# Kernel optimization log

Hardware: AMD Instinct MI355X
Metric: run time of the kernel (lower is better)

Reference implementation:

```python
"""YOCO-style hybrid decoder trunk: causal multi-scale pooling layers followed by differential-attention layers that all read one shared K/V.

Inputs: x (BATCH, SEQ, D_MODEL) float32 plus all learned parameters (see setup_inputs).
Output: (BATCH, SEQ, D_MODEL).
Layers 0..N_A-1: x += PoolMixer(RMSNorm(x)); x += SqReLU-MLP(RMSNorm(x)).
After layer N_A-1, one K/V (differential key pairs + values) is projected from RMSNorm(x).
Layers N_A..DEPTH-1: x += DiffAttn(RMSNorm(x); shared K/V, T5 relative bias); x += SqReLU-MLP(RMSNorm(x)).
"""
import math
import jax, jax.numpy as jnp
from jax import lax

D_MODEL = 1024
BATCH = 8
SEQ = 2048
DEPTH = 4

N_A = DEPTH // 2
N_B = DEPTH - N_A
POOL_WINDOWS = (2, 4, 8, 16)
N_GROUPS = len(POOL_WINDOWS)
GROUP_DIM = D_MODEL // N_GROUPS
N_HEADS = 8
HEAD_DIM = D_MODEL // (2 * N_HEADS)
V_DIM = 2 * HEAD_DIM
QK_WIDTH = N_HEADS * 2 * HEAD_DIM
V_WIDTH = N_HEADS * V_DIM
D_FF = 4 * D_MODEL
N_BUCKETS = 32
MAX_DISTANCE = 128
Q_BLOCK = 128
EPS = 1e-6


def _rmsnorm(x, g):
    xf = x.astype(jnp.float32)
    y = xf * lax.rsqrt(jnp.mean(xf * xf, axis=-1, keepdims=True) + EPS)
    return (y * g.astype(jnp.float32)).astype(x.dtype)


def _t5_bucket(rel):
    n = jnp.maximum(rel, 0)
    max_exact = N_BUCKETS // 2
    is_small = n < max_exact
    nf = jnp.maximum(n, 1).astype(jnp.float32)
    large = max_exact + (jnp.log(nf / max_exact) / math.log(MAX_DISTANCE / max_exact)
                         * (N_BUCKETS - max_exact)).astype(jnp.int32)
    large = jnp.minimum(large, N_BUCKETS - 1)
    return jnp.where(is_small, n, large)


def _pool_mixer(h, pool_w, pool_scale):
    b, s, _ = h.shape
    hg = h.reshape(b, s, N_GROUPS, GROUP_DIM).astype(jnp.float32)
    c = jnp.cumsum(hg, axis=1)
    c = jnp.concatenate([jnp.zeros((b, 1, N_GROUPS, GROUP_DIM), jnp.float32), c], axis=1)
    t = jnp.arange(s)
    outs = []
    for g, w in enumerate(POOL_WINDOWS):
        lo = jnp.maximum(t + 1 - w, 0)
        win_sum = c[:, 1:, g] - c[:, lo, g]
        cnt = (t + 1 - lo).astype(jnp.float32)
        outs.append(win_sum / cnt[None, :, None])
    pooled = jnp.stack(outs, axis=2)
    m = (pooled - hg).astype(h.dtype)
    y = jnp.einsum('bsgc,gcd->bsgd', m, pool_w).reshape(b, s, D_MODEL)
    return y * pool_scale


def _mlp(h, w_in, w_out):
    a = jnp.square(jax.nn.relu(h @ w_in))
    return a @ w_out


def _diff_attn(h, k, v, w_q, q_norm, lam_q1, lam_k1, lam_q2, lam_k2, subln, w_o, rel_bias, lambda_init):
    b, s, _ = h.shape
    q = (h @ w_q).reshape(b, s, N_HEADS, 2, HEAD_DIM)
    q = _rmsnorm(q, q_norm) * (HEAD_DIM ** -0.5)
    lam = (jnp.exp(jnp.sum(lam_q1.astype(jnp.float32) * lam_k1.astype(jnp.float32)))
           - jnp.exp(jnp.sum(lam_q2.astype(jnp.float32) * lam_k2.astype(jnp.float32)))
           + lambda_init)
    nb = s // Q_BLOCK
    qb = q.reshape(b, nb, Q_BLOCK, N_HEADS, 2, HEAD_DIM).transpose(1, 0, 2, 3, 4, 5)
    kpos = jnp.arange(s)

    def block(args):
        i, qi = args
        qpos = i * Q_BLOCK + jnp.arange(Q_BLOCK)
        rel = qpos[:, None] - kpos[None, :]
        bias = rel_bias[_t5_bucket(rel)].astype(jnp.float32).transpose(2, 0, 1)
        sc = jnp.einsum('bqhcd,bkhcd->bhcqk', qi, k).astype(jnp.float32)
        sc = sc + bias[None, :, None]
        sc = jnp.where((rel >= 0)[None, None, None], sc, -jnp.inf)
        p = jax.nn.softmax(sc, axis=-1)
        a = p[:, :, 0] - lam * p[:, :, 1]
        return jnp.einsum('bhqk,bkhe->bqhe', a.astype(v.dtype), v)

    o = lax.map(block, (jnp.arange(nb), qb))
    o = o.transpose(1, 0, 2, 3, 4).reshape(b, s, N_HEADS, V_DIM)
    o = _rmsnorm(o, subln) * (1.0 - lambda_init)
    return o.reshape(b, s, V_WIDTH) @ w_o


def setup_inputs(seed: int = 0) -> dict:
    key = jax.random.key(seed)
    ks = jax.random.split(key, 24)
    f = jnp.float32
    nrm = lambda k, shape, sc: jax.random.normal(k, shape, f) * sc
    return {
        "x": nrm(ks[0], (BATCH, SEQ, D_MODEL), 1.0),
        "norm_mix": 1.0 + nrm(ks[1], (DEPTH, D_MODEL), 0.05),
        "norm_mlp": 1.0 + nrm(ks[2], (DEPTH, D_MODEL), 0.05),
        "pool_w": nrm(ks[3], (N_A, N_GROUPS, GROUP_DIM, GROUP_DIM), GROUP_DIM ** -0.5),
        "pool_scale": 1.0 + nrm(ks[4], (N_A, D_MODEL), 0.05),
        "kv_norm": 1.0 + nrm(ks[5], (D_MODEL,), 0.05),
        "w_kv": nrm(ks[6], (D_MODEL, QK_WIDTH + V_WIDTH), D_MODEL ** -0.5),
        "k_norm": 1.0 + nrm(ks[7], (HEAD_DIM,), 0.05),
        "rel_bias": nrm(ks[8], (N_BUCKETS, N_HEADS), 0.5),
        "w_q": nrm(ks[9], (N_B, D_MODEL, QK_WIDTH), D_MODEL ** -0.5),
        "q_norm": 1.0 + nrm(ks[10], (N_B, HEAD_DIM), 0.05),
        "lam_q1": nrm(ks[11], (N_B, HEAD_DIM), 0.1),
        "lam_k1": nrm(ks[12], (N_B, HEAD_DIM), 0.1),
        "lam_q2": nrm(ks[13], (N_B, HEAD_DIM), 0.1),
        "lam_k2": nrm(ks[14], (N_B, HEAD_DIM), 0.1),
        "subln": 1.0 + nrm(ks[15], (N_B, V_DIM), 0.05),
        "w_o": nrm(ks[16], (N_B, V_WIDTH, D_MODEL), V_WIDTH ** -0.5),
        "w_mlp_in": nrm(ks[17], (DEPTH, D_MODEL, D_FF), D_MODEL ** -0.5),
        "w_mlp_out": nrm(ks[18], (DEPTH, D_FF, D_MODEL), D_FF ** -0.5),
    }


def reference(x, norm_mix, norm_mlp, pool_w, pool_scale, kv_norm, w_kv, k_norm, rel_bias,
              w_q, q_norm, lam_q1, lam_k1, lam_q2, lam_k2, subln, w_o, w_mlp_in, w_mlp_out):
    b, s, _ = x.shape
    k_sh = None
    v_sh = None
    for l in range(DEPTH):
        h = _rmsnorm(x, norm_mix[l])
        if l < N_A:
            x = x + _pool_mixer(h, pool_w[l], pool_scale[l])
        else:
            j = l - N_A
            lambda_init = 0.8 - 0.6 * math.exp(-0.3 * l)
            x = x + _diff_attn(h, k_sh, v_sh, w_q[j], q_norm[j], lam_q1[j], lam_k1[j],
                               lam_q2[j], lam_k2[j], subln[j], w_o[j], rel_bias, lambda_init)
        x = x + _mlp(_rmsnorm(x, norm_mlp[l]), w_mlp_in[l], w_mlp_out[l])
        if l == N_A - 1:
            kv = _rmsnorm(x, kv_norm) @ w_kv
            k_sh = _rmsnorm(kv[..., :QK_WIDTH].reshape(b, s, N_HEADS, 2, HEAD_DIM), k_norm)
            v_sh = kv[..., QK_WIDTH:].reshape(b, s, N_HEADS, V_DIM)
    return x
```

## Files before the change

### kernel.hip

```cpp
#include <hip/hip_runtime.h>
#include <cstdint>
#include <cmath>
#include <cstdio>

typedef unsigned short bf16;
constexpr int BATCH = 8, SEQ = 2048, DM = 1024, M = BATCH * SEQ, FF = 4096, NH = 8, HD = 64, VD = 128;
constexpr float EPS = 1e-6f;
constexpr float LOG2E = 1.4426950408889634f;

__device__ __forceinline__ unsigned f2bf(float f) { unsigned u = __float_as_uint(f); return (u + 0x7fffu + ((u >> 16) & 1u)) >> 16; }
__device__ __forceinline__ float bf2f(unsigned h) { return __uint_as_float(h << 16); }
__device__ __forceinline__ unsigned pk2(float lo, float hi) { return f2bf(lo) | (f2bf(hi) << 16); }

constexpr size_t MiB = 1u << 20;
constexpr size_t WS_CTL = 0, CTL_ZERO_BYTES = 64 * 1024;
constexpr size_t WS_SSQ = MiB / 2, WS_SSQ2 = 3 * MiB / 4;
constexpr size_t WS_WIN = 1 * MiB;
constexpr size_t WS_WOUT = 9 * MiB;
constexpr size_t WS_WQKV = 17 * MiB;
constexpr size_t WS_WQ1 = 23 * MiB;
constexpr size_t WS_WO = 25 * MiB;
constexpr size_t WS_POOL = 29 * MiB;
constexpr size_t WS_XB = 32 * MiB;
constexpr size_t WS_K = 64 * MiB, WS_V = 96 * MiB;
constexpr size_t WS_A = 128 * MiB;
constexpr size_t WS_Q = 128 * MiB, WS_O = 132 * MiB, WS_MB = 192 * MiB;
constexpr size_t Q8_BGAP = 14 * MiB;
constexpr size_t QO_BGAP = 6 * MiB;
constexpr int CW_BAR = 4096;

__device__ __forceinline__ float row_rstd(const float* ssq, int row) { return rsqrtf((ssq[row] + ssq[M + row] + ssq[2 * M + row] + ssq[3 * M + row]) * (1.f / DM) + EPS); }
__device__ __forceinline__ float wave_max(float v) { for (int o = 1; o < 64; o <<= 1) v = fmaxf(v, __shfl_xor(v, o)); return v; }
__device__ __forceinline__ float wave_sum(float v) { for (int o = 1; o < 64; o <<= 1) v += __shfl_xor(v, o); return v; }
__device__ __forceinline__ int t5_bucket(int rel) {
    if (rel < 16) return rel;
    int l = 16 + (int)(logf((float)rel / 16.f) / logf(8.f) * 16.f);
    return l < 31 ? l : 31;
}
namespace pg8 {
#define PG8_LAS __attribute__((address_space(3)))
typedef unsigned short bf16_t;
typedef short bf16x8 __attribute__((ext_vector_type(8)));
typedef float f32x4 __attribute__((ext_vector_type(4)));
typedef unsigned u32x4 __attribute__((ext_vector_type(4)));
constexpr int BM = 256, BK = 64, HALF = 128, HTB = HALF * BK * 2  , STAGE_BYTES = 8 * HTB, NXCD = 8, WGM = 8;

__host__ __device__ __forceinline__ int lds_byte(int r, int c) { const int st = (r >> 4) * 2 + (c >> 5), rr = r & 15, cc = c & 31, ob = rr * 64 + cc * 2; return st * 1024 + (ob ^ (((ob >> 9) & 1) << 5)); }
__host__ __device__ __forceinline__ void stage_rc(int b, int& R, int& C) { const int st = b / 1024, sb = b % 1024, swz = sb ^ (((sb >> 9) & 1) << 5); R = (st >> 1) * 16 + swz / 64; C = (st & 1) * 32 + (swz % 64) / 2; }
__host__ __device__ __forceinline__ int perm32(int rho) { const int n = rho >> 4, i = rho & 15; return 8 * (i >> 2) + 4 * n + (i & 3); }

struct Unit { int pm, pn; };
struct Gemm { const bf16_t* A; const bf16_t* Bt; int M, N, K; size_t a_grp, a_bat; };

struct StaticOrder {
    int nM, nN, nwg, G, c;
    __host__ __device__ __forceinline__ void init(int M, int N, int G_, int c_) { nM = M / BM; nN = N / BM; nwg = nM * nN; G = G_; c = c_; }
    __host__ __device__ __forceinline__ bool next(int i, Unit& u) const {
        const long L = (long)i * G + c; if (L >= nwg) return false;
        int wgid = (int)L; { const int q = nwg / NXCD, r = nwg % NXCD, xcd = wgid % NXCD, off = wgid / NXCD; wgid = (xcd < r ? xcd * (q + 1) : r * (q + 1) + (xcd - r) * q) + off; }
        const int nig = WGM * nN, gid = wgid / nig, fm = gid * WGM, gsz = (nM - fm) < WGM ? (nM - fm) : WGM;
        u.pm = fm + ((wgid % nig) % gsz); u.pn = (wgid % nig) / gsz; return true;
    }
    __device__ __forceinline__ void a_ready(const Unit&) const {}
    __device__ __forceinline__ void done(const Unit&) const {}
};

__device__ __forceinline__ unsigned cvt_pk_bf16(float lo, float hi) { unsigned r; asm volatile("v_cvt_pk_bf16_f32 %0, %1, %2" : "=v"(r) : "v"(lo), "v"(hi)); return r; }
__device__ __forceinline__ float rstd_of(const float* ssq, int row) { return rsqrtf((ssq[row] + ssq[::M + row] + ssq[2 * ::M + row] + ssq[3 * ::M + row]) * (1.f / ::DM) + ::EPS); }

struct EpiMlpIn {
    static constexpr bool PERM = true, AFTER_DRAIN = false, HEADPERM = false;
    bf16_t* O;
    __device__ __forceinline__ void operator()(const f32x4 (&acc)[2][2][4][2], const Unit& u, int wr, int wc, int fr, int fq) const {
        const int row0 = u.pm * BM + wr * 64 + fr, col0 = u.pn * BM + wc * 32 + 8 * fq;
#pragma unroll
        for (int ai = 0; ai < 2; ++ai)
#pragma unroll
            for (int m = 0; m < 4; ++m) { const int row = row0 + ai * HALF + m * 16; bf16_t* rowp = O + (size_t)row * ::FF + col0;
#pragma unroll
                for (int bj = 0; bj < 2; ++bj) { f32x4 v0 = acc[ai][bj][m][0], v1 = acc[ai][bj][m][1];
#pragma unroll
                    for (int e = 0; e < 4; ++e) { v0[e] = fmaxf(v0[e] * __builtin_fabsf(v0[e]), 0.f); v1[e] = fmaxf(v1[e] * __builtin_fabsf(v1[e]), 0.f); }
                    u32x4 w; w.x = cvt_pk_bf16(v0[0], v0[1]); w.y = cvt_pk_bf16(v0[2], v0[3]); w.z = cvt_pk_bf16(v1[0], v1[1]); w.w = cvt_pk_bf16(v1[2], v1[3]);
                    *(u32x4*)(rowp + bj * HALF) = w; } }
    }
};

struct EpiQKV {
    static constexpr bool PERM = true, AFTER_DRAIN = false, HEADPERM = true;
    unsigned char* q; unsigned char* k; bf16_t* v; const float* ssq; const float* qn; const float* kn; int part0; const float* ssq_old; const float* colmax;
    __device__ __forceinline__ void operator()(const f32x4 (&acc)[2][2][4][2], const Unit& u, int wr, int wc, int fr, int fq) const {
        const int part = part0 + (u.pn >> 2), seg = (u.pn & 3) * 4 + wc;
        bf16_t* dst = v + seg * 64 + 8 * fq; unsigned char* dst8 = (part == 0 ? q + (size_t)(u.pm >> 3) * ::Q8_BGAP : k) + seg * 64 + 8 * fq;
        const float* gw = part == 0 ? qn : kn; const float gs = part == 0 ? ::LOG2E : 1.f;
        const int row0 = u.pm * BM + wr * 64 + fr;
        const float sc0 = colmax[u.pn * 8 + wc * 2] * (1.f / 127.f), sc1 = colmax[u.pn * 8 + wc * 2 + 1] * (1.f / 127.f);
        float rs[2][4];
#pragma unroll
        for (int ai = 0; ai < 2; ++ai)
#pragma unroll
            for (int m = 0; m < 4; ++m) rs[ai][m] = rstd_of(ssq, row0 + ai * HALF + m * 16) * (8.f / 127.f) / rstd_of(ssq_old, row0 + ai * HALF + m * 16);
#pragma unroll
        for (int ai = 0; ai < 2; ++ai)
#pragma unroll
            for (int m = 0; m < 4; ++m) { const int row = row0 + ai * HALF + m * 16; const float r = rs[ai][m];
                f32x4 x[2][2]; float s = 0.f;
#pragma unroll
                for (int bj = 0; bj < 2; ++bj)
#pragma unroll
                    for (int n = 0; n < 2; ++n) { typedef int v4i_ __attribute__((ext_vector_type(4))); const v4i_ ai_ = __builtin_bit_cast(v4i_, acc[ai][bj][m][n]);
                        x[bj][n] = (f32x4){(float)ai_[0], (float)ai_[1], (float)ai_[2], (float)ai_[3]} * (r * (bj ? sc1 : sc0)); const f32x4 t = x[bj][n] * x[bj][n]; s += (t[0] + t[1]) + (t[2] + t[3]); }
                s += __shfl_xor(s, 16); s += __shfl_xor(s, 32);
                const float hr = part < 2 ? rsqrtf(s * (1.f / 64.f) + ::EPS) : 1.f;
#pragma unroll
                for (int bj = 0; bj < 2; ++bj) { const f32x4 one_ = {1.f, 1.f, 1.f, 1.f};
                    const f32x4 w0 = part < 2 ? *(const f32x4*)(gw + 32 * bj + 8 * fq) * gs : one_, w1 = part < 2 ? *(const f32x4*)(gw + 32 * bj + 8 * fq + 4) * gs : one_;
                    const f32x4 y0 = x[bj][0] * hr * w0, y1 = x[bj][1] * hr * w1;
                    if (part < 2) { int lo = __builtin_amdgcn_cvt_pk_fp8_f32(y0[0], y0[1], 0, false); lo = __builtin_amdgcn_cvt_pk_fp8_f32(y0[2], y0[3], lo, true);
                        int hi = __builtin_amdgcn_cvt_pk_fp8_f32(y1[0], y1[1], 0, false); hi = __builtin_amdgcn_cvt_pk_fp8_f32(y1[2], y1[3], hi, true);
                        typedef int i32x2_ __attribute__((ext_vector_type(2))); *(i32x2_*)(dst8 + (size_t)row * 1024 + 32 * bj) = (i32x2_){lo, hi}; }
                    else { u32x4 o; o.x = cvt_pk_bf16(y0[0], y0[1]); o.y = cvt_pk_bf16(y0[2], y0[3]); o.z = cvt_pk_bf16(y1[0], y1[1]); o.w = cvt_pk_bf16(y1[2], y1[3]);
                        *(u32x4*)(dst + (size_t)row * ::DM + 32 * bj) = o; } } }
    }
};

struct EpiResid {
    static constexpr bool PERM = true, AFTER_DRAIN = true, HEADPERM = false;
    const float* xin_f32; float* xout_f32; bf16_t* xb; const float* scale; float* ssq; const float* rsq_in; unsigned char* xq = nullptr;
    __device__ __forceinline__ void fused(f32x4 (&acc)[2][2][4][2], const Unit& u, int wr, int wc, int fr, int fq, PG8_LAS unsigned char* lds, int wid, int lane) const {
        PG8_LAS float* P = (PG8_LAS float*)lds;
        const int col0 = u.pn * BM + wc * 32 + 8 * fq;
        if (rsq_in) {
#pragma unroll
            for (int ai = 0; ai < 2; ++ai)
#pragma unroll
                for (int m = 0; m < 4; ++m) { const float r = rstd_of(rsq_in, u.pm * BM + ai * HALF + wr * 64 + m * 16 + fr), r2 = r * r;
#pragma unroll
                    for (int bj = 0; bj < 2; ++bj)
#pragma unroll
                        for (int n = 0; n < 2; ++n) acc[ai][bj][m][n] *= r2; }
        }
        if (scale) {
#pragma unroll
            for (int bj = 0; bj < 2; ++bj)
#pragma unroll
                for (int n = 0; n < 2; ++n) { const f32x4 sv = *(const f32x4*)(scale + col0 + bj * HALF + n * 4);
#pragma unroll
                    for (int ai = 0; ai < 2; ++ai)
#pragma unroll
                        for (int m = 0; m < 4; ++m) acc[ai][bj][m][n] *= sv; }
        }
#pragma unroll
        for (int ai = 0; ai < 2; ++ai) {
            u32x4 xr[4][2]; f32x4 xf[4][2][2];
            if (xin_f32) {
#pragma unroll
                for (int m = 0; m < 4; ++m)
#pragma unroll
                    for (int bj = 0; bj < 2; ++bj) { const float* p = xin_f32 + (size_t)(u.pm * BM + ai * HALF + wr * 64 + m * 16 + fr) * ::DM + col0 + bj * HALF; xf[m][bj][0] = *(const f32x4*)p; xf[m][bj][1] = *(const f32x4*)(p + 4); }
            } else {
#pragma unroll
                for (int m = 0; m < 4; ++m)
#pragma unroll
                    for (int bj = 0; bj < 2; ++bj) xr[m][bj] = *(const u32x4*)(xb + (size_t)(u.pm * BM + ai * HALF + wr * 64 + m * 16 + fr) * ::DM + col0 + bj * HALF);
#pragma unroll
                for (int m = 0; m < 4; ++m)
#pragma unroll
                    for (int bj = 0; bj < 2; ++bj) { const u32x4 w = xr[m][bj];
                        xf[m][bj][0] = (f32x4){__uint_as_float(w.x << 16), __uint_as_float(w.x & 0xffff0000u), __uint_as_float(w.y << 16), __uint_as_float(w.y & 0xffff0000u)};
                        xf[m][bj][1] = (f32x4){__uint_as_float(w.z << 16), __uint_as_float(w.z & 0xffff0000u), __uint_as_float(w.w << 16), __uint_as_float(w.w & 0xffff0000u)}; }
            }
#pragma unroll
            for (int m = 0; m < 4; ++m) { const int r = ai * HALF + wr * 64 + m * 16 + fr; const size_t off = (size_t)(u.pm * BM + r) * ::DM + col0; float s = 0.f;
                const float qinv = xq ? (127.f / 8.f) * rstd_of(rsq_in, u.pm * BM + r) : 0.f;
#pragma unroll
                for (int bj = 0; bj < 2; ++bj) { const f32x4 y0 = xf[m][bj][0] + acc[ai][bj][m][0], y1 = xf[m][bj][1] + acc[ai][bj][m][1];
                    u32x4 w; w.x = cvt_pk_bf16(y0[0], y0[1]); w.y = cvt_pk_bf16(y0[2], y0[3]); w.z = cvt_pk_bf16(y1[0], y1[1]); w.w = cvt_pk_bf16(y1[2], y1[3]);
                    *(u32x4*)(xb + off + bj * HALF) = w;
                    if (xq) { unsigned t_[8];
#pragma unroll
                        for (int i = 0; i < 4; ++i) { t_[i] = __float_as_uint(__builtin_amdgcn_fmed3f(y0[i] * qinv, -127.f, 127.f) + 12582912.f); t_[4 + i] = __float_as_uint(__builtin_amdgcn_fmed3f(y1[i] * qinv, -127.f, 127.f) + 12582912.f); }
                        typedef unsigned u32x2_ __attribute__((ext_vector_type(2))); u32x2_ o8;
                        o8.x = __builtin_amdgcn_perm(t_[1], t_[0], 0x0c0c0400u) | __builtin_amdgcn_perm(t_[3], t_[2], 0x04000c0cu);
                        o8.y = __builtin_amdgcn_perm(t_[5], t_[4], 0x0c0c0400u) | __builtin_amdgcn_perm(t_[7], t_[6], 0x04000c0cu);
                        *(u32x2_*)(xq + off + bj * HALF) = o8; }
                    if (xout_f32) { *(f32x4*)(xout_f32 + off + bj * HALF) = y0; *(f32x4*)(xout_f32 + off + bj * HALF + 4) = y1; }
                    const f32x4 t0 = y0 * y0, t1 = y1 * y1; s += ((t0[0] + t0[1]) + (t0[2] + t0[3])) + ((t1[0] + t1[1]) + (t1[2] + t1[3])); }
                s += __shfl_xor(s, 16); s += __shfl_xor(s, 32);
                if (fq == 0) P[r * 4 + wc] = s; }
            asm volatile("" ::: "memory");
        }
        asm volatile("s_waitcnt lgkmcnt(0)" ::: "memory"); __builtin_amdgcn_s_barrier(); asm volatile("" ::: "memory");
        const int t = wid * 64 + lane;
        if (t < 256) ssq[(size_t)u.pn * ::M + u.pm * BM + t] = (P[t * 4 + 0] + P[t * 4 + 1]) + (P[t * 4 + 2] + P[t * 4 + 3]);
    }
};

template <class Epi, class Sched, bool ALIGN_EPI = false, bool SP2 = false, bool I8 = false>
__device__ __forceinline__ void gemm_phase(PG8_LAS unsigned char* lds, const Gemm g, const Sched& S, const Epi& E, const int tid) {
    const int wid = __builtin_amdgcn_readfirstlane(tid >> 6), lane = tid & 63, wr = wid >> 2, wc = wid & 3, fr = lane & 15, fq = lane >> 4;
    const int K = g.K, nt = K / BK;
    unsigned voffA[2], voffB[2];
#pragma unroll
    for (int i = 0; i < 2; ++i) { int R, C; stage_rc(tid * 16 + i * 8192, R, C); const int Rb = Epi::HEADPERM ? ((R >> 5) * 64 + perm32(R & 31)) : (Epi::PERM ? ((R & ~31) + perm32(R & 31)) : R);
        voffA[i] = (unsigned)(R * K + C) * 2u; voffB[i] = (unsigned)(Rb * K + C) * 2u; }
    const size_t kstep = (size_t)(BK * 2);
    const size_t hstep = (size_t)HALF * K * 2;
    const size_t tstep = 2 * hstep; const size_t hstepB = Epi::HEADPERM ? (size_t)32 * K * 2 : hstep;
    const unsigned ldsw = (unsigned)wid * 1024u;
    const int aoff = lds_byte(wr * 64 + fr, fq * 8), boff = lds_byte(wc * 32 + fr, fq * 8);
#define PG8_SA(b, h) (((b) * 2 + (h)) * HTB)
#define PG8_SB(b, h) ((4 + (b) * 2 + (h)) * HTB)
#define PG8_STAGE(bufoff, gbase, voff) do { _Pragma("unroll") for (int _i = 0; _i < 2; ++_i) \
        __builtin_amdgcn_global_load_lds((const unsigned*)((const char*)(gbase) + (voff)[_i]), (PG8_LAS unsigned*)(lds + (bufoff) + ldsw + _i * 8192), 16, 0, 0); } while (0)
#define PG8_LDA(dst, b, h) do { _Pragma("unroll") for (int m = 0; m < 4; ++m) _Pragma("unroll") for (int k = 0; k < 2; ++k) dst[m][k] = *(const PG8_LAS bf16x8*)(lds + PG8_SA(b, h) + aoff + m * 2048 + k * 1024); } while (0)
#define PG8_LDB(dst, b, h) do { _Pragma("unroll") for (int n = 0; n < 2; ++n) _Pragma("unroll") for (int k = 0; k < 2; ++k) dst[n][k] = *(const PG8_LAS bf16x8*)(lds + PG8_SB(b, h) + boff + n * 2048 + k * 1024); } while (0)
#define PG8_MMA(ai, bj, At, Bt) do { __builtin_amdgcn_s_setprio(1); _Pragma("unroll") for (int m = 0; m < 4; ++m) _Pragma("unroll") for (int n = 0; n < 2; ++n) _Pragma("unroll") for (int k = 0; k < 2; ++k) \
        { if constexpr (I8) { typedef int v4i_ __attribute__((ext_vector_type(4))); acc[ai][bj][m][n] = __builtin_bit_cast(f32x4, __builtin_amdgcn_mfma_i32_16x16x64_i8(__builtin_bit_cast(v4i_, Bt[n][k]), __builtin_bit_cast(v4i_, At[m][k]), __builtin_bit_cast(v4i_, acc[ai][bj][m][n]), 0, 0, 0)); } \
          else acc[ai][bj][m][n] = __builtin_amdgcn_mfma_f32_16x16x32_bf16(Bt[n][k], At[m][k], acc[ai][bj][m][n], 0, 0, 0); } __builtin_amdgcn_s_setprio(0); } while (0)
// ... 322 lines not shown
        bf16* orow = P.O + (size_t)b * QO_BGAP + (rowbase + qw0 + row) * DM + h * 128 + half * 64; const f32x4* sw = (const f32x4*)(P.subln + half * 64);
#pragma unroll
        for (int i = 0; i < 8; ++i) { const f32x4 a = v[2 * i] * rr * sw[2 * i], bq = v[2 * i + 1] * rr * sw[2 * i + 1];
            u32x4 w; w.x = cvtpk_s(a[0], a[1]); w.y = cvtpk_s(a[2], a[3]); w.z = cvtpk_s(bq[0], bq[1]); w.w = cvtpk_s(bq[2], bq[3]); *(u32x4*)(orow + 8 * i) = w; }
    }
    ATT_WAIT_BAR(0);
#undef ATT_DMA
}

__device__ __forceinline__ void attn_phase(const Params& P, LAS unsigned char* lds, int tid, int vcu) {
    const int lane = tid & 63, x = vcu >> 5, j2 = vcu & 31, j = j2 & 15;
    LAS float* Tb = (LAS float*)(lds + LDS_TB);
    for (int i = tid; i < NH * TB_N; i += 512) { const int h = i / TB_N, d = i % TB_N - TB_OFF;
        Tb[i] = d < 0 ? -INFINITY : (P.rel_bias[t5_bucket(d) * NH + h] - P.rel_bias[31 * NH + h]) * LOG2E; }
    const float lam = expf(wave_sum(P.lq1[lane] * P.lk1[lane])) - expf(wave_sum(P.lq2[lane] * P.lk2[lane])) + P.lambda_init;
    asm volatile("s_waitcnt lgkmcnt(0)" ::: "memory"); __syncthreads();
    for (int k = 0; k < 4; ++k) { const int bh = 8 * x + 2 * k + (j2 >> 4), qb = (k & 1) ? 15 - j : j; attn_unit(P, bh >> 3, bh & 7, qb, lam, lds, tid); }
}
#undef ATT_WAIT_BAR
#undef SBAR
}

struct Frame { LAS unsigned char* lds; int tid, lane, wave, vcu, G; };
__device__ __forceinline__ void conv_loads(const float* W, int N, int item, int lane, float (&v)[32]) {
    const int nblk = N / 32, kb = item / nblk, nb = item % nblk; const float* src = W + (size_t)(64 * kb + (lane >> 5)) * N + 32 * nb + (lane & 31);
#pragma unroll
    for (int i = 0; i < 32; ++i) v[i] = src[(size_t)(2 * i) * N];
}
__device__ __forceinline__ void conv_finish(int K, int N, const float* gain, bf16* WT, LAS float* scr, int item, int lane, const float (&v)[32]) {
    const int nblk = N / 32, kb = item / nblk, nb = item % nblk, k0 = 64 * kb, n0 = 32 * nb, c = lane & 7;
    float gv[8];
#pragma unroll
    for (int i = 0; i < 8; ++i) gv[i] = gain ? gain[k0 + 8 * c + i] : 1.f;
#pragma unroll
    for (int i = 0; i < 32; ++i) scr[(2 * i + (lane >> 5)) * 33 + (lane & 31)] = v[i];
    LDS_WAIT(); asm volatile("" ::: "memory");
#pragma unroll
    for (int j = 0; j < 4; ++j) { const int n = (lane >> 3) + 8 * j; const LAS float* s = scr + (8 * c) * 33 + n;
        v4u o; o.x = pk2(s[0 * 33] * gv[0], s[1 * 33] * gv[1]); o.y = pk2(s[2 * 33] * gv[2], s[3 * 33] * gv[3]); o.z = pk2(s[4 * 33] * gv[4], s[5 * 33] * gv[5]); o.w = pk2(s[6 * 33] * gv[6], s[7 * 33] * gv[7]);
        *(GAS v4u*)(WT + (size_t)(n0 + n) * K + k0 + 8 * c) = o; }
    LDS_WAIT(); asm volatile("" ::: "memory");
}
__device__ __forceinline__ void conv_mat(const Frame& F, const float* W, int K, int N, const float* gain, bf16* WT, int rot) {
    LAS float* scr = (LAS float*)(F.lds + F.wave * 16384);
    const int NGW = F.G * NWAVES, gw = (F.vcu * NWAVES + F.wave + rot) % NGW, nit = (K / 64) * (N / 32);
    for (int it = 2 * gw; it < nit; it += 2 * NGW) { float va[32], vb[32];
        conv_loads(W, N, it, F.lane, va); if (it + 1 < nit) conv_loads(W, N, it + 1, F.lane, vb);
        conv_finish(K, N, gain, WT, scr, it, F.lane, va); if (it + 1 < nit) conv_finish(K, N, gain, WT, scr, it + 1, F.lane, vb); }
}
__device__ __forceinline__ void conv_colmax(const Frame& F, const float* W, int K, int N, const float* gain, float* colmax, int rot) {
    const int NGW = F.G * NWAVES, gw = (F.vcu * NWAVES + F.wave + rot) % NGW, nit = (K / 64) * (N / 32), nblk = N / 32;
    for (int it = gw; it < nit; it += NGW) { float v[32]; conv_loads(W, N, it, F.lane, v);
        const int kb = it / nblk, nb = it % nblk; float m = 0.f;
#pragma unroll
        for (int i = 0; i < 32; ++i) m = fmaxf(m, fabsf(v[i] * (gain ? gain[64 * kb + 2 * i + (F.lane >> 5)] : 1.f)));
#pragma unroll
        for (int o = 1; o < 64; o <<= 1) m = fmaxf(m, __builtin_bit_cast(float, __builtin_amdgcn_ds_bpermute((F.lane ^ o) << 2, __builtin_bit_cast(int, m))));
        if (F.lane == 0) atomicMax((unsigned*)colmax + nb, __float_as_uint(m)); }
}
__device__ __forceinline__ void conv_finish_i8(int K, int N, const float* gain, const float* colmax, unsigned char* WT, LAS float* scr, int item, int lane, const float (&v)[32]) {
    const int nblk = N / 32, kb = item / nblk, nb = item % nblk, k0 = 64 * kb, n0 = 32 * nb, c = lane & 7;
    float gv[8];
#pragma unroll
    for (int i = 0; i < 8; ++i) gv[i] = gain ? gain[k0 + 8 * c + i] : 1.f;
#pragma unroll
    for (int i = 0; i < 32; ++i) scr[(2 * i + (lane >> 5)) * 33 + (lane & 31)] = v[i];
    LDS_WAIT(); asm volatile("" ::: "memory");
#pragma unroll
    for (int j = 0; j < 4; ++j) { const int n = (lane >> 3) + 8 * j; const LAS float* s = scr + (8 * c) * 33 + n;
        const float cm = colmax[nb], inv = cm > 0.f ? 127.f / cm : 0.f; unsigned t[8];
#pragma unroll
        for (int i = 0; i < 8; ++i) t[i] = __float_as_uint(__builtin_amdgcn_fmed3f(s[i * 33] * gv[i] * inv, -127.f, 127.f) + 12582912.f);
        v2u o; o.x = __builtin_amdgcn_perm(t[1], t[0], 0x0c0c0400u) | __builtin_amdgcn_perm(t[3], t[2], 0x04000c0cu); o.y = __builtin_amdgcn_perm(t[5], t[4], 0x0c0c0400u) | __builtin_amdgcn_perm(t[7], t[6], 0x04000c0cu);
        *(GAS v2u*)(WT + (size_t)(n0 + n) * K + k0 + 8 * c) = o; }
    LDS_WAIT(); asm volatile("" ::: "memory");
}
__device__ __forceinline__ void conv_mat_i8(const Frame& F, const float* W, int K, int N, const float* gain, const float* colmax, unsigned char* WT, int rot) {
    LAS float* scr = (LAS float*)(F.lds + F.wave * 16384);
    const int NGW = F.G * NWAVES, gw = (F.vcu * NWAVES + F.wave + rot) % NGW, nit = (K / 64) * (N / 32);
    for (int it = 2 * gw; it < nit; it += 2 * NGW) { float va[32], vb[32];
        conv_loads(W, N, it, F.lane, va); if (it + 1 < nit) conv_loads(W, N, it + 1, F.lane, vb);
        conv_finish_i8(K, N, gain, colmax, WT, scr, it, F.lane, va); if (it + 1 < nit) conv_finish_i8(K, N, gain, colmax, WT, scr, it + 1, F.lane, vb); }
}
__device__ __forceinline__ f32x4 ld_row4(const float* x, const bf16* xb, size_t idx) {
    if (x) return *(const GAS f32x4*)(x + idx);
    const v2u w = *(const GAS v2u*)(xb + idx); return (f32x4){__uint_as_float(w.x << 16), __uint_as_float(w.x & 0xffff0000u), __uint_as_float(w.y << 16), __uint_as_float(w.y & 0xffff0000u)};
}
template <int WIN> __device__ __forceinline__ void pool_walk(const float* x, const bf16* xb, const LAS float* rs, size_t rowb, int t0, int ts, int g, int lane, const f32x4 gv, bf16* MB) {
    const int ch = g * 256 + lane * 4;
    f32x4 prv[16], cur[16];
#pragma unroll
    for (int i = 0; i < 16; ++i) { const int t = ts - 16 + i; prv[i] = (f32x4){0.f, 0.f, 0.f, 0.f}; if (t >= 0) prv[i] = ld_row4(x, xb, (rowb + t) * DM + ch) * rs[t - t0 + 16]; }
    f32x4 s = {0.f, 0.f, 0.f, 0.f};
#pragma unroll
    for (int j = 1; j < WIN; ++j) s += prv[16 - j];
#pragma unroll
    for (int cb = 0; cb < 2; ++cb) {
#pragma unroll
        for (int i = 0; i < 16; ++i) { const int t = ts + 16 * cb + i; cur[i] = ld_row4(x, xb, (rowb + t) * DM + ch) * rs[t - t0 + 16]; }
#pragma unroll
        for (int i = 0; i < 16; ++i) { const int t = ts + 16 * cb + i;
            s += cur[i];
            const int cnt = (t + 1) < WIN ? (t + 1) : WIN; const f32x4 m = (s * (1.f / (float)cnt) - cur[i]) * gv;
            v2u o; o.x = pk2(m.x, m.y); o.y = pk2(m.z, m.w);
            *(GAS v2u*)(MB + ((size_t)g * M + rowb + t) * 256 + lane * 4) = o;
            const int oi = 16 + i - WIN + 1;
            s -= oi < 16 ? prv[oi] : cur[oi - 16]; }
#pragma unroll
        for (int i = 0; i < 16; ++i) prv[i] = cur[i];
    }
}
__device__ __forceinline__ void rows_ssq(const Frame& F, const float* x, float* ssq) {
    const int NGW = F.G * NWAVES, gw = F.vcu * NWAVES + F.wave;
    for (int m0 = gw * 4; m0 < M; m0 += NGW * 4) { f32x4 v[4][4]; float s[4];
#pragma unroll
        for (int r = 0; r < 4; ++r)
#pragma unroll
            for (int j = 0; j < 4; ++j) v[r][j] = ((const GAS f32x4*)(x + (size_t)(m0 + r) * DM))[F.lane + 64 * j];
#pragma unroll
        for (int r = 0; r < 4; ++r) { s[r] = 0.f;
#pragma unroll
            for (int j = 0; j < 4; ++j) s[r] += (v[r][j].x * v[r][j].x + v[r][j].y * v[r][j].y) + (v[r][j].z * v[r][j].z + v[r][j].w * v[r][j].w); }
#pragma unroll
        for (int o = 1; o < 64; o <<= 1)
#pragma unroll
            for (int r = 0; r < 4; ++r) s[r] += __builtin_bit_cast(float, __builtin_amdgcn_ds_bpermute((F.lane ^ o) << 2, __builtin_bit_cast(int, s[r])));
        if (F.lane < 4) { const float sv = F.lane == 0 ? s[0] : F.lane == 1 ? s[1] : F.lane == 2 ? s[2] : s[3]; ssq[m0 + F.lane] = sv; ssq[M + m0 + F.lane] = 0.f; ssq[2 * M + m0 + F.lane] = 0.f; ssq[3 * M + m0 + F.lane] = 0.f; } }
}
__device__ __forceinline__ void pool_prepass_unit(const Frame& F, int pm, int g, const float* x, const bf16* xb, const float* ssq, const float* gain, bf16* MB) {
    const int b = pm >> 3, t0 = (pm & 7) * 256; const size_t rowb = (size_t)b * SEQ;
    LAS float* rs = (LAS float*)F.lds;
    if (F.tid < 272) { const int t = t0 - 16 + F.tid; if (t >= 0) rs[F.tid] = row_rstd(ssq, (int)rowb + t); }
    LDS_WAIT(); __syncthreads();
    const int ts = t0 + 32 * F.wave;
    const f32x4 gv = *(const f32x4*)(gain + g * 256 + F.lane * 4);
    if (g == 0) pool_walk<2>(x, xb, rs, rowb, t0, ts, g, F.lane, gv, MB); else if (g == 1) pool_walk<4>(x, xb, rs, rowb, t0, ts, g, F.lane, gv, MB);
    else if (g == 2) pool_walk<8>(x, xb, rs, rowb, t0, ts, g, F.lane, gv, MB); else pool_walk<16>(x, xb, rs, rowb, t0, ts, g, F.lane, gv, MB);
    VM_WAIT(); __syncthreads();
}

struct MArgs { const float* in[19]; float* out; unsigned char* ws; int ph_lo, ph_hi, use_bar, li; float lam0, lam1; };
constexpr int N_PHASES = 18;
#ifndef DUP_TYPE
#define DUP_TYPE -1
#endif
enum { T_PRE = 0, T_POOL, T_MLPIN, T_MLPOUT, T_QKV, T_ATTN, T_OPROJ };
__host__ __device__ __forceinline__ int ph_type(int ph) { if (ph < 8) { const int s = ph & 3; return s == 0 ? T_PRE : s == 1 ? T_POOL : s == 2 ? T_MLPIN : T_MLPOUT; }
    const int s = (ph - 8) % 5; return s == 0 ? T_QKV : s == 1 ? T_ATTN : s == 2 ? T_OPROJ : s == 3 ? T_MLPIN : T_MLPOUT; }
__host__ __device__ __forceinline__ int ph_layer(int ph) { return ph < 8 ? ph / 4 : 2 + (ph - 8) / 5; }

__global__ void __launch_bounds__(NWAVES * 64, 2) mega(MArgs a) {
    extern __shared__ __attribute__((aligned(16))) unsigned char lds_raw[];
    Frame F; F.lds = (LAS unsigned char*)lds_raw; F.tid = threadIdx.x; F.lane = F.tid & 63; F.wave = __builtin_amdgcn_readfirstlane(F.tid >> 6);
    F.G = gridDim.x; { const int bx = blockIdx.x; F.vcu = (F.G % 8 == 0) ? (bx % 8) * (F.G / 8) + bx / 8 : bx; }
    volatile LAS unsigned* MISC = (volatile LAS unsigned*)(F.lds + MISC_OFF);
    unsigned char* ws0 = a.ws;
    for (int u = F.tid; u < (LDS_BYTES - LDSCTL_OFF) / 4; u += NWAVES * 64) ((LAS unsigned*)(F.lds + LDSCTL_OFF))[u] = 0u;
    __syncthreads();
    unsigned* barw = (unsigned*)(ws0 + WS_CTL) + CW_BAR + a.li * XCD_BAR_WORDS;
    XcdBarrier bar; bar.bar = barw; bar.x = 0; bar.st = nullptr;
    if (a.use_bar) bar = xcd_barrier_post(barw, MISC + 8, (unsigned)(F.vcu >> 5));

    for (int it = 2 * a.ph_lo; it < 2 * a.ph_hi; ++it) { const int ph = it >> 1, rep = it & 1;
        const int ty = ph_type(ph), l = ph_layer(ph);
        { int t_ = threadIdx.x; asm volatile("" : "+v"(t_)); F.tid = t_; F.lane = t_ & 63; F.wave = __builtin_amdgcn_readfirstlane(t_ >> 6); }
        size_t zz = 0; asm volatile("" : "+s"(zz));
            unsigned char* ws = a.ws + zz;
        const float* x0 = (a.in[0] + zz); const float* norm_mix = (a.in[1] + zz); const float* norm_mlp = (a.in[2] + zz); const float* pool_w = (a.in[3] + zz); const float* pool_scale = (a.in[4] + zz);
        const float* kv_norm = (a.in[5] + zz); const float* w_kv = (a.in[6] + zz); const float* k_norm = (a.in[7] + zz); const float* w_q = (a.in[9] + zz); const float* q_norm = (a.in[10] + zz);
        const float* rel_bias = (a.in[8] + zz); const float* lq1 = (a.in[11] + zz); const float* lk1 = (a.in[12] + zz); const float* lq2 = (a.in[13] + zz); const float* lk2 = (a.in[14] + zz); const float* subln = (a.in[15] + zz);
        const float* w_o = (a.in[16] + zz); const float* w_in = (a.in[17] + zz); const float* w_out = (a.in[18] + zz);
        float* X = a.out + zz; float* SSQ = (float*)(ws + WS_SSQ); float* SSQ2 = (float*)(ws + WS_SSQ2);
        bf16* WIN = (bf16*)(ws + WS_WIN); bf16* WOUT = (bf16*)(ws + WS_WOUT); bf16* WQKV = (bf16*)(ws + WS_WQKV); bf16* WQ1 = (bf16*)(ws + WS_WQ1); bf16* WO = (bf16*)(ws + WS_WO); bf16* POOL = (bf16*)(ws + WS_POOL);
        unsigned char* XB8 = ws + WS_K + 16 * MiB;
        float* CMAX = (float*)(ws + WS_CTL + 32768);
        bf16* XB = (bf16*)(ws + WS_XB); bf16* Kb = (bf16*)(ws + WS_K); bf16* Vb = (bf16*)(ws + WS_V); bf16* Ab = (bf16*)(ws + WS_A); bf16* Qb = (bf16*)(ws + WS_Q); bf16* Ob = (bf16*)(ws + WS_O); bf16* MB = (bf16*)(ws + WS_MB);
        if (rep == 0 && !(ty == DUP_TYPE && (ty == T_PRE || ty == T_MLPIN || ty == T_QKV || ty == T_ATTN))) continue;
        if (ty == T_PRE) {
            if (l == 1) {
                pg8::StaticOrder S; S.init(M, DM, F.G, (int)blockIdx.x); pg8::Unit u0; S.next(0, u0);
                pool_prepass_unit(F, u0.pm, u0.pn, nullptr, XB, SSQ2, norm_mix + l * DM, MB);
            } else {
                for (int i = 0; i < 8; ++i) conv_mat(F, pool_w + (size_t)i * 65536, 256, 256, nullptr, POOL + (size_t)i * 65536, i * 32);
                rows_ssq(F, x0, SSQ2);
            }
        } else if (ty == T_MLPIN) {
            pg8::Gemm g{XB, WIN, M, FF, DM, 0, 0}; pg8::StaticOrder S; S.init(M, FF, F.G, (int)blockIdx.x);
            pg8::EpiMlpIn E{Ab};
            pg8::gemm_phase<pg8::EpiMlpIn, pg8::StaticOrder, true, true>(F.lds, g, S, E, F.tid);
        } else if (ty == T_QKV) {
            const int N = l == 2 ? 3 * DM : DM;
            pg8::Gemm g{(const bf16*)XB8, l == 2 ? WQKV : WQ1, M, N, DM / 2, 0, 0}; pg8::StaticOrder S; S.init(M, N, F.G, (int)blockIdx.x);
            pg8::EpiQKV E{(unsigned char*)Qb, (unsigned char*)Kb, Vb, SSQ2, q_norm + (l - 2) * 64, k_norm, 0, SSQ, CMAX + (l == 2 ? 0 : 96)};
            pg8::gemm_phase<pg8::EpiQKV, pg8::StaticOrder, true, true, true>(F.lds, g, S, E, F.tid);
        } else if (ty == T_ATTN) {
            const int j = l - 2;
            attn::Params AP{(const unsigned char*)Qb, (const unsigned char*)Kb, Vb, Ob, rel_bias, lq1 + j * 64, lk1 + j * 64, lq2 + j * 64, lk2 + j * 64, subln + j * 128, j == 0 ? a.lam0 : a.lam1};
            attn::attn_phase(AP, F.lds, F.tid, F.vcu);
        } else {
            pg8::Gemm g; pg8::EpiResid E;
            pg8::StaticOrder S; S.init(M, DM, F.G, (int)blockIdx.x);
            if (ty == T_POOL) { if (l == 0) { pg8::Unit u0; S.next(0, u0); pool_prepass_unit(F, u0.pm, u0.pn, x0, XB, SSQ2, norm_mix, MB); }
                g = pg8::Gemm{MB, POOL + (size_t)l * 4 * 65536, M, DM, 256, (size_t)M * 256 * 2, 0}; E = pg8::EpiResid{l == 0 ? x0 : nullptr, nullptr, XB, pool_scale + l * DM, SSQ, nullptr}; }
            else if (ty == T_MLPOUT) {
                g = pg8::Gemm{Ab, WOUT, M, DM, FF, 0, 0}; E = pg8::EpiResid{nullptr, l == 3 ? X : nullptr, XB, nullptr, SSQ2, SSQ, (l == 1 || l == 2) ? XB8 : nullptr}; }
            else { g = pg8::Gemm{Ob, WO + (size_t)(l - 2) * DM * DM, M, DM, DM, 0, QO_BGAP * 2}; E = pg8::EpiResid{nullptr, nullptr, XB, nullptr, SSQ, nullptr}; }
            pg8::gemm_phase<pg8::EpiResid, pg8::StaticOrder, false, true>(F.lds, g, S, E, F.tid);
        }
        if (rep == 0) __syncthreads();
        else if (ph + 1 < a.ph_hi) {
            const bool loc_seam = MISC[13] != 0u && ((0x15AD0u >> ph) & 1u) != 0u;
            xcd_barrier_arrive(bar, loc_seam);
            if (ty == T_MLPOUT && l == 0) conv_mat(F, w_in + (size_t)DM * FF, DM, FF, norm_mlp + DM, WIN, 0);
            if (ty == T_PRE && l == 1) conv_mat(F, w_out + (size_t)DM * FF, FF, DM, nullptr, WOUT, 0);
            if (ty == T_ATTN) { conv_mat(F, w_in + (size_t)l * DM * FF, DM, FF, norm_mlp + l * DM, WIN, 0); conv_mat(F, w_out + (size_t)l * DM * FF, FF, DM, nullptr, WOUT, 1024); }
            if (ph == 0) conv_mat(F, w_in, DM, FF, norm_mlp, WIN, 0);
            if (ph == 1) { conv_mat(F, w_out, FF, DM, nullptr, WOUT, 0); conv_colmax(F, w_q, DM, DM, norm_mix + 2 * DM, CMAX, 1024); conv_colmax(F, w_kv, DM, 2 * DM, kv_norm, CMAX + 32, 1536); }
            if (ph == 2) { conv_mat_i8(F, w_q, DM, DM, norm_mix + 2 * DM, CMAX, (unsigned char*)WQKV, 0); conv_mat_i8(F, w_kv, DM, 2 * DM, kv_norm, CMAX + 32, (unsigned char*)WQKV + (size_t)DM * DM, 512); }
            if (ph == 5) { conv_mat(F, w_o, DM, DM, nullptr, WO, 0); conv_colmax(F, w_q + (size_t)DM * DM, DM, DM, norm_mix + 3 * DM, CMAX + 96, 1024); }
            if (ty == T_ATTN && l == 2) { conv_mat_i8(F, w_q + (size_t)DM * DM, DM, DM, norm_mix + 3 * DM, CMAX + 96, (unsigned char*)WQ1, 0); conv_mat(F, w_o + (size_t)DM * DM, DM, DM, nullptr, WO + (size_t)DM * DM, 512); }
            xcd_barrier_wait(bar);
            if (ph == a.ph_lo) xcd_barrier_check_regular(bar, 8u, 32u);
        }
    }
}

extern "C" void kernel_launch(void* const* d_in, const int* in_sizes, int n_in, void* d_out, int out_size, void* d_ws, size_t ws_size, hipStream_t stream) {
    static int ready = 0;
    if (!ready) { ready = 1;
        int dev = 0, cus = 0, per_cu = 0;
        (void)hipFuncSetAttribute((const void*)mega, hipFuncAttributeMaxDynamicSharedMemorySize, LDS_BYTES);
        if (hipGetDevice(&dev) != hipSuccess || hipDeviceGetAttribute(&cus, hipDeviceAttributeMultiprocessorCount, dev) != hipSuccess) cus = 0;
        if (hipOccupancyMaxActiveBlocksPerMultiprocessor(&per_cu, (const void*)mega, NWAVES * 64, LDS_BYTES) != hipSuccess) per_cu = 0;
        (void)hipGetLastError();
        if (cus != 256 || per_cu < 1) fprintf(stderr, "kernel_launch: built for 256 CUs with one resident workgroup each; this device reports %d CUs, %d workgroups per CU\n", cus, per_cu);
    }
    (void)hipMemsetAsync((char*)d_ws + WS_CTL, 0, CTL_ZERO_BYTES, stream);
    MArgs a{};
    for (int i = 0; i < 19; ++i) a.in[i] = (const float*)d_in[i];
    a.out = (float*)d_out; a.ws = (unsigned char*)d_ws;
    a.lam0 = (float)(0.8 - 0.6 * exp(-0.3 * 2.0)); a.lam1 = (float)(0.8 - 0.6 * exp(-0.3 * 3.0));
    a.ph_lo = 0; a.ph_hi = N_PHASES; a.use_bar = 1; a.li = 0;
    hipLaunchKernelGGL(mega, dim3(256), dim3(NWAVES * 64), LDS_BYTES, stream, a);
}
```

Measured before the change: 1.446 ms.

## Quantize MLP-in GEMM to int8 for layers 1-3 with per-row activation scales

Layers 1-3 now run the MLP input projection as an int8 GEMM. A new pass quantizes the bf16 normalized activations per row into int8 with a row scale. The MLP-in weights are converted to int8 with per-column max scales computed in earlier phases, and the epilogue dequantizes by column scale before the squared ReLU. The residual epilogue folds the row scale into the rstd correction. This is meant to halve operand bandwidth and use the faster int8 MFMA path, at the cost of an extra quantization pass plus barrier and some loss of accuracy.

```diff
diff --git a/kernel.hip b/kernel.hip
--- a/kernel.hip
+++ b/kernel.hip
@@ -70,15 +70,17 @@
 
 struct EpiMlpIn {
     static constexpr bool PERM = true, AFTER_DRAIN = false, HEADPERM = false;
-    bf16_t* O;
+    bf16_t* O; const float* colmax;
     __device__ __forceinline__ void operator()(const f32x4 (&acc)[2][2][4][2], const Unit& u, int wr, int wc, int fr, int fq) const {
         const int row0 = u.pm * BM + wr * 64 + fr, col0 = u.pn * BM + wc * 32 + 8 * fq;
+        const float sc0 = colmax ? colmax[u.pn * 8 + wc] * (1.f / 127.f) : 0.f, sc1 = colmax ? colmax[u.pn * 8 + 4 + wc] * (1.f / 127.f) : 0.f;
 #pragma unroll
         for (int ai = 0; ai < 2; ++ai)
 #pragma unroll
             for (int m = 0; m < 4; ++m) { const int row = row0 + ai * HALF + m * 16; bf16_t* rowp = O + (size_t)row * ::FF + col0;
 #pragma unroll
-                for (int bj = 0; bj < 2; ++bj) { f32x4 v0 = acc[ai][bj][m][0], v1 = acc[ai][bj][m][1];
+                for (int bj = 0; bj < 2; ++bj) { typedef int v4i_ __attribute__((ext_vector_type(4))); const v4i_ i0 = __builtin_bit_cast(v4i_, acc[ai][bj][m][0]), i1 = __builtin_bit_cast(v4i_, acc[ai][bj][m][1]); const float sc = bj ? sc1 : sc0;
+                    f32x4 v0 = colmax ? (f32x4){(float)i0[0], (float)i0[1], (float)i0[2], (float)i0[3]} * sc : acc[ai][bj][m][0], v1 = colmax ? (f32x4){(float)i1[0], (float)i1[1], (float)i1[2], (float)i1[3]} * sc : acc[ai][bj][m][1];
 #pragma unroll
                     for (int e = 0; e < 4; ++e) { v0[e] = fmaxf(v0[e] * __builtin_fabsf(v0[e]), 0.f); v1[e] = fmaxf(v1[e] * __builtin_fabsf(v1[e]), 0.f); }
                     u32x4 w; w.x = cvt_pk_bf16(v0[0], v0[1]); w.y = cvt_pk_bf16(v0[2], v0[3]); w.z = cvt_pk_bf16(v1[0], v1[1]); w.w = cvt_pk_bf16(v1[2], v1[3]);
@@ -126,7 +128,7 @@
 
 struct EpiResid {
     static constexpr bool PERM = true, AFTER_DRAIN = true, HEADPERM = false;
-    const float* xin_f32; float* xout_f32; bf16_t* xb; const float* scale; float* ssq; const float* rsq_in; unsigned char* xq = nullptr;
+    const float* xin_f32; float* xout_f32; bf16_t* xb; const float* scale; float* ssq; const float* rsq_in; unsigned char* xq = nullptr; const float* srow = nullptr;
     __device__ __forceinline__ void fused(f32x4 (&acc)[2][2][4][2], const Unit& u, int wr, int wc, int fr, int fq, PG8_LAS unsigned char* lds, int wid, int lane) const {
         PG8_LAS float* P = (PG8_LAS float*)lds;
         const int col0 = u.pn * BM + wc * 32 + 8 * fq;
@@ -134,7 +136,7 @@
 #pragma unroll
             for (int ai = 0; ai < 2; ++ai)
 #pragma unroll
-                for (int m = 0; m < 4; ++m) { const float r = rstd_of(rsq_in, u.pm * BM + ai * HALF + wr * 64 + m * 16 + fr), r2 = r * r;
+                for (int m = 0; m < 4; ++m) { const int rr_ = u.pm * BM + ai * HALF + wr * 64 + m * 16 + fr; const float r = rstd_of(rsq_in, rr_) * (srow ? srow[rr_] : 1.f), r2 = r * r;
 #pragma unroll
                     for (int bj = 0; bj < 2; ++bj)
 #pragma unroll
@@ -623,6 +625,28 @@
         conv_loads(W, N, it, F.lane, va); if (it + 1 < nit) conv_loads(W, N, it + 1, F.lane, vb);
         conv_finish_i8(K, N, gain, colmax, WT, scr, it, F.lane, va); if (it + 1 < nit) conv_finish_i8(K, N, gain, colmax, WT, scr, it + 1, F.lane, vb); }
 }
+__device__ __forceinline__ void quant_rows(const Frame& F, const bf16* XB, unsigned char* XQ, float* srow, int row0) {
+    v4u xa[8], xb2[8];
+#pragma unroll
+    for (int i = 0; i < 8; ++i) { const bf16* p = XB + (size_t)(row0 + 8 * F.wave + i) * DM + 16 * F.lane; xa[i] = *(const GAS v4u*)p; xb2[i] = *(const GAS v4u*)(p + 8); }
+#pragma unroll
+    for (int i = 0; i < 8; ++i) { const int row = row0 + 8 * F.wave + i; float x[16];
+#pragma unroll
+        for (int j = 0; j < 4; ++j) { x[2 * j] = __uint_as_float(xa[i][j] << 16); x[2 * j + 1] = __uint_as_float(xa[i][j] & 0xffff0000u); x[8 + 2 * j] = __uint_as_float(xb2[i][j] << 16); x[9 + 2 * j] = __uint_as_float(xb2[i][j] & 0xffff0000u); }
+        float m = 0.f;
+#pragma unroll
+        for (int j = 0; j < 16; ++j) m = fmaxf(m, fabsf(x[j]));
+#pragma unroll
+        for (int o = 1; o < 64; o <<= 1) m = fmaxf(m, __builtin_bit_cast(float, __builtin_amdgcn_ds_bpermute((F.lane ^ o) << 2, __builtin_bit_cast(int, m))));
+        const float inv = m > 0.f ? 127.f / m : 0.f; unsigned t[16];
+#pragma unroll
+        for (int j = 0; j < 16; ++j) t[j] = __float_as_uint(x[j] * inv + 12582912.f);
+        v4u o;
+#pragma unroll
+        for (int j = 0; j < 4; ++j) o[j] = __builtin_amdgcn_perm(t[4 * j + 1], t[4 * j], 0x0c0c0400u) | __builtin_amdgcn_perm(t[4 * j + 3], t[4 * j + 2], 0x04000c0cu);
+        *(GAS v4u*)(XQ + (size_t)row * DM + 16 * F.lane) = o;
+        if (F.lane == 0) srow[row] = m * (1.f / 127.f); }
+}
 __device__ __forceinline__ f32x4 ld_row4(const float* x, const bf16* xb, size_t idx) {
     if (x) return *(const GAS f32x4*)(x + idx);
     const v2u w = *(const GAS v2u*)(xb + idx); return (f32x4){__uint_as_float(w.x << 16), __uint_as_float(w.x & 0xffff0000u), __uint_as_float(w.y << 16), __uint_as_float(w.y & 0xffff0000u)};
@@ -714,6 +738,7 @@
         float* X = a.out + zz; float* SSQ = (float*)(ws + WS_SSQ); float* SSQ2 = (float*)(ws + WS_SSQ2);
         bf16* WIN = (bf16*)(ws + WS_WIN); bf16* WOUT = (bf16*)(ws + WS_WOUT); bf16* WQKV = (bf16*)(ws + WS_WQKV); bf16* WQ1 = (bf16*)(ws + WS_WQ1); bf16* WO = (bf16*)(ws + WS_WO); bf16* POOL = (bf16*)(ws + WS_POOL);
         unsigned char* XB8 = ws + WS_K + 16 * MiB;
+        float* SROW = (float*)(ws + 131072);
         float* CMAX = (float*)(ws + WS_CTL + 32768);
         bf16* XB = (bf16*)(ws + WS_XB); bf16* Kb = (bf16*)(ws + WS_K); bf16* Vb = (bf16*)(ws + WS_V); bf16* Ab = (bf16*)(ws + WS_A); bf16* Qb = (bf16*)(ws + WS_Q); bf16* Ob = (bf16*)(ws + WS_O); bf16* MB = (bf16*)(ws + WS_MB);
         if (rep == 0 && !(ty == DUP_TYPE && (ty == T_PRE || ty == T_MLPIN || ty == T_QKV || ty == T_ATTN))) continue;
@@ -726,9 +751,16 @@
                 rows_ssq(F, x0, SSQ2);
             }
         } else if (ty == T_MLPIN) {
-            pg8::Gemm g{XB, WIN, M, FF, DM, 0, 0}; pg8::StaticOrder S; S.init(M, FF, F.G, (int)blockIdx.x);
-            pg8::EpiMlpIn E{Ab};
-            pg8::gemm_phase<pg8::EpiMlpIn, pg8::StaticOrder, true, true>(F.lds, g, S, E, F.tid);
+            pg8::StaticOrder S; S.init(M, FF, F.G, (int)blockIdx.x);
+            if (l == 0) {
+                pg8::Gemm g{XB, WIN, M, FF, DM, 0, 0}; pg8::EpiMlpIn E{Ab, nullptr};
+                pg8::gemm_phase<pg8::EpiMlpIn, pg8::StaticOrder, true, true, false>(F.lds, g, S, E, F.tid);
+            } else {
+                { pg8::Unit u0; S.next(0, u0); quant_rows(F, XB, XB8, SROW, u0.pm * 256 + 64 * (u0.pn & 3)); }
+                if (rep == 1 && a.use_bar) { xcd_barrier_arrive(bar, MISC[13] != 0u); xcd_barrier_wait(bar); } else __syncthreads();
+                pg8::Gemm g{(const bf16*)XB8, WIN, M, FF, DM / 2, 0, 0}; pg8::EpiMlpIn E{Ab, CMAX + 128 + 128 * l};
+                pg8::gemm_phase<pg8::EpiMlpIn, pg8::StaticOrder, true, true, true>(F.lds, g, S, E, F.tid);
+            }
         } else if (ty == T_QKV) {
             const int N = l == 2 ? 3 * DM : DM;
             pg8::Gemm g{(const bf16*)XB8, l == 2 ? WQKV : WQ1, M, N, DM / 2, 0, 0}; pg8::StaticOrder S; S.init(M, N, F.G, (int)blockIdx.x);
@@ -744,7 +776,7 @@
             if (ty == T_POOL) { if (l == 0) { pg8::Unit u0; S.next(0, u0); pool_prepass_unit(F, u0.pm, u0.pn, x0, XB, SSQ2, norm_mix, MB); }
                 g = pg8::Gemm{MB, POOL + (size_t)l * 4 * 65536, M, DM, 256, (size_t)M * 256 * 2, 0}; E = pg8::EpiResid{l == 0 ? x0 : nullptr, nullptr, XB, pool_scale + l * DM, SSQ, nullptr}; }
             else if (ty == T_MLPOUT) {
-                g = pg8::Gemm{Ab, WOUT, M, DM, FF, 0, 0}; E = pg8::EpiResid{nullptr, l == 3 ? X : nullptr, XB, nullptr, SSQ2, SSQ, (l == 1 || l == 2) ? XB8 : nullptr}; }
+                g = pg8::Gemm{Ab, WOUT, M, DM, FF, 0, 0}; E = pg8::EpiResid{nullptr, l == 3 ? X : nullptr, XB, nullptr, SSQ2, SSQ, (l == 1 || l == 2) ? XB8 : nullptr, l == 0 ? nullptr : SROW}; }
             else { g = pg8::Gemm{Ob, WO + (size_t)(l - 2) * DM * DM, M, DM, DM, 0, QO_BGAP * 2}; E = pg8::EpiResid{nullptr, nullptr, XB, nullptr, SSQ, nullptr}; }
             pg8::gemm_phase<pg8::EpiResid, pg8::StaticOrder, false, true>(F.lds, g, S, E, F.tid);
         }
@@ -752,13 +784,14 @@
         else if (ph + 1 < a.ph_hi) {
             const bool loc_seam = MISC[13] != 0u && ((0x15AD0u >> ph) & 1u) != 0u;
             xcd_barrier_arrive(bar, loc_seam);
-            if (ty == T_MLPOUT && l == 0) conv_mat(F, w_in + (size_t)DM * FF, DM, FF, norm_mlp + DM, WIN, 0);
+            if (ty == T_MLPOUT && l == 0) conv_mat_i8(F, w_in + (size_t)DM * FF, DM, FF, norm_mlp + DM, CMAX + 256, (unsigned char*)WIN, 0);
             if (ty == T_PRE && l == 1) conv_mat(F, w_out + (size_t)DM * FF, FF, DM, nullptr, WOUT, 0);
-            if (ty == T_ATTN) { conv_mat(F, w_in + (size_t)l * DM * FF, DM, FF, norm_mlp + l * DM, WIN, 0); conv_mat(F, w_out + (size_t)l * DM * FF, FF, DM, nullptr, WOUT, 1024); }
-            if (ph == 0) conv_mat(F, w_in, DM, FF, norm_mlp, WIN, 0);
-            if (ph == 1) { conv_mat(F, w_out, FF, DM, nullptr, WOUT, 0); conv_colmax(F, w_q, DM, DM, norm_mix + 2 * DM, CMAX, 1024); conv_colmax(F, w_kv, DM, 2 * DM, kv_norm, CMAX + 32, 1536); }
+            if (ty == T_ATTN) { conv_mat_i8(F, w_in + (size_t)l * DM * FF, DM, FF, norm_mlp + l * DM, CMAX + 128 + 128 * l, (unsigned char*)WIN, 0); conv_mat(F, w_out + (size_t)l * DM * FF, FF, DM, nullptr, WOUT, 1024); }
+            if (ph == 0) { conv_mat(F, w_in, DM, FF, norm_mlp, WIN, 0); conv_colmax(F, w_q, DM, DM, norm_mix + 2 * DM, CMAX, 1024); conv_colmax(F, w_kv, DM, 2 * DM, kv_norm, CMAX + 32, 1536); }
+            if (ph == 1) { conv_mat(F, w_out, FF, DM, nullptr, WOUT, 0); conv_colmax(F, w_in + (size_t)DM * FF, DM, FF, norm_mlp + DM, CMAX + 256, 0); }
+            if (ph == 10) conv_colmax(F, w_in + (size_t)3 * DM * FF, DM, FF, norm_mlp + 3 * DM, CMAX + 512, 0);
             if (ph == 2) { conv_mat_i8(F, w_q, DM, DM, norm_mix + 2 * DM, CMAX, (unsigned char*)WQKV, 0); conv_mat_i8(F, w_kv, DM, 2 * DM, kv_norm, CMAX + 32, (unsigned char*)WQKV + (size_t)DM * DM, 512); }
-            if (ph == 5) { conv_mat(F, w_o, DM, DM, nullptr, WO, 0); conv_colmax(F, w_q + (size_t)DM * DM, DM, DM, norm_mix + 3 * DM, CMAX + 96, 1024); }
+            if (ph == 5) { conv_colmax(F, w_in + (size_t)2 * DM * FF, DM, FF, norm_mlp + 2 * DM, CMAX + 384, 512);     conv_mat(F, w_o, DM, DM, nullptr, WO, 0); conv_colmax(F, w_q + (size_t)DM * DM, DM, DM, norm_mix + 3 * DM, CMAX + 96, 1024); }
             if (ty == T_ATTN && l == 2) { conv_mat_i8(F, w_q + (size_t)DM * DM, DM, DM, norm_mix + 3 * DM, CMAX + 96, (unsigned char*)WQ1, 0); conv_mat(F, w_o + (size_t)DM * DM, DM, DM, nullptr, WO + (size_t)DM * DM, 512); }
             xcd_barrier_wait(bar);
             if (ph == a.ph_lo) xcd_barrier_check_regular(bar, 8u, 32u);
```

Result: faster. 1.362 ms (-5.8%).
